# Kernel optimization log

Hardware: AMD Instinct MI355X
Metric: run time of the kernel (lower is better)

## Reference

```python
"""Two-layer interleaved hybrid decoder trunk (causal).

Layer 0 uses token mixer A (causal multi-scale pooling, PoolFormer style),
layer 1 uses token mixer B (MoBA block-sparse attention with learned block
choice, QK-norm and rotary). Every layer is a single pre-RMSNorm sub-layer whose
input projection also yields a SiLU gate path (Mamba-block style widening) that
multiplies the mixer output before the output projection.

Inputs:  x (BATCH, SEQ, D_MODEL) float32 plus per-layer weights.
Output:  (BATCH, SEQ, D_MODEL) float32 residual stream after DEPTH layers.
"""
import jax, jax.numpy as jnp
from jax import lax

D_MODEL = 1024
BATCH = 2
SEQ = 8192
DEPTH = 2

EXPAND = 2
D_INNER = EXPAND * D_MODEL
POOL_WINDOWS = (2, 4, 8, 16)
N_POOL_GROUPS = len(POOL_WINDOWS)
POOL_GROUP_DIM = D_INNER // N_POOL_GROUPS
HEAD_DIM = 128
N_HEADS = D_INNER // HEAD_DIM
MOBA_BLOCK = 256
MOBA_TOPK = 3
Q_CHUNK = 16
ROPE_THETA = 10000.0
EPS = 1e-6


def rms_norm(x, g):
    xf = x.astype(jnp.float32)
    y = xf * lax.rsqrt(jnp.mean(xf * xf, axis=-1, keepdims=True) + EPS)
    return (y * g.astype(jnp.float32)).astype(x.dtype)


def rope(x):
    S = x.shape[2]
    inv = ROPE_THETA ** (-jnp.arange(0, HEAD_DIM, 2, dtype=jnp.float32) / HEAD_DIM)
    ang = jnp.arange(S, dtype=jnp.float32)[:, None] * inv[None, :]
    cos, sin = jnp.cos(ang), jnp.sin(ang)
    xf = x.astype(jnp.float32)
    x1, x2 = xf[..., : HEAD_DIM // 2], xf[..., HEAD_DIM // 2:]
    out = jnp.concatenate([x1 * cos - x2 * sin, x2 * cos + x1 * sin], axis=-1)
    return out.astype(x.dtype)


def pool_mixer(u, w_pool, pool_scale):
    B, S, _ = u.shape
    uf = u.astype(jnp.float32).reshape(B, S, N_POOL_GROUPS, POOL_GROUP_DIM)
    cs = jnp.cumsum(uf, axis=1)
    pos = jnp.arange(1, S + 1, dtype=jnp.float32)
    outs = []
    for g, w in enumerate(POOL_WINDOWS):
        cg = cs[:, :, g]
        lag = jnp.pad(cg, ((0, 0), (w, 0), (0, 0)))[:, :S]
        cnt = jnp.minimum(pos, float(w))[None, :, None]
        outs.append((cg - lag) / cnt - uf[:, :, g])
    pooled = jnp.stack(outs, axis=2).astype(u.dtype)
    mixed = jnp.einsum('bsgc,gcd->bsgd', pooled, w_pool).reshape(B, S, D_INNER)
    return mixed * pool_scale


def pool_layer(x, norm_g, w_in, w_pool, pool_scale, w_out):
    h = rms_norm(x, norm_g)
    u, z = jnp.split(h @ w_in, 2, axis=-1)
    y = pool_mixer(u, w_pool, pool_scale) * jax.nn.silu(z)
    return x + y @ w_out


def moba_attention(q, k, v):
    B, H, S, dh = q.shape
    nb = -(-S // MOBA_BLOCK)
    pad = nb * MOBA_BLOCK - S
    kp = jnp.pad(k, ((0, 0), (0, 0), (0, pad), (0, 0)))
    vp = jnp.pad(v, ((0, 0), (0, 0), (0, pad), (0, 0)))
    kb = kp.reshape(B, H, nb, MOBA_BLOCK, dh)
    vb = vp.reshape(B, H, nb, MOBA_BLOCK, dh)
    k_mean = jnp.mean(kb.astype(jnp.float32), axis=3)

    q_blk = jnp.arange(S) // MOBA_BLOCK
    gate = jnp.einsum('bhsd,bhnd->bhsn', q.astype(jnp.float32), k_mean)
    past = jnp.arange(nb)[None, :] < q_blk[:, None]
    gate = jnp.where(past, gate, -jnp.inf)
    n_sel = min(MOBA_TOPK, nb)
    _, sel = lax.top_k(gate, n_sel)
    sel_valid = sel < q_blk[:, None]

    nc = S // Q_CHUNK

    def to_chunks(t):
        return jnp.moveaxis(t.reshape(B, H, nc, Q_CHUNK, *t.shape[3:]), 2, 0)

    scale = HEAD_DIM ** -0.5
    gather = jax.vmap(jax.vmap(lambda blocks, idx: blocks[idx]))

    def chunk_fn(args):
        c, qc, selc, validc = args
        start = c * Q_CHUNK
        own = start // MOBA_BLOCK
        k_own = lax.dynamic_slice_in_dim(kp, own * MOBA_BLOCK, MOBA_BLOCK, axis=2)
        v_own = lax.dynamic_slice_in_dim(vp, own * MOBA_BLOCK, MOBA_BLOCK, axis=2)
        q_pos = start + jnp.arange(Q_CHUNK)
        k_pos = own * MOBA_BLOCK + jnp.arange(MOBA_BLOCK)
        s_own = jnp.einsum('bhqd,bhkd->bhqk', qc, k_own).astype(jnp.float32) * scale
        s_own = jnp.where(k_pos[None, :] <= q_pos[:, None], s_own, -jnp.inf)
        k_sel = gather(kb, selc)
        v_sel = gather(vb, selc)
        s_sel = jnp.einsum('bhqd,bhqnkd->bhqnk', qc, k_sel).astype(jnp.float32) * scale
        s_sel = jnp.where(validc[..., None], s_sel, -jnp.inf)
        s = jnp.concatenate([s_own, s_sel.reshape(B, H, Q_CHUNK, n_sel * MOBA_BLOCK)], axis=-1)
        p = jax.nn.softmax(s, axis=-1).astype(v.dtype)
        p_own = p[..., :MOBA_BLOCK]
        p_sel = p[..., MOBA_BLOCK:].reshape(B, H, Q_CHUNK, n_sel, MOBA_BLOCK)
        return (jnp.einsum('bhqk,bhkd->bhqd', p_own, v_own)
                + jnp.einsum('bhqnk,bhqnkd->bhqd', p_sel, v_sel))

    out = lax.map(chunk_fn, (jnp.arange(nc), to_chunks(q), to_chunks(sel), to_chunks(sel_valid)))
    return jnp.moveaxis(out, 0, 2).reshape(B, H, S, dh)


def moba_layer(x, norm_g, w_in, q_norm, k_norm, w_out):
    B, S, _ = x.shape
    h = rms_norm(x, norm_g)
    q, k, v, z = jnp.split(h @ w_in, 4, axis=-1)

    def heads(t):
        return t.reshape(B, S, N_HEADS, HEAD_DIM).transpose(0, 2, 1, 3)

    q = rope(rms_norm(heads(q), q_norm))
    k = rope(rms_norm(heads(k), k_norm))
    v = heads(v)
    o = moba_attention(q, k, v).transpose(0, 2, 1, 3).reshape(B, S, D_INNER)
    return x + (o * jax.nn.silu(z)) @ w_out


def setup_inputs(seed: int = 0) -> dict:
    key = jax.random.key(seed)
    ks = jax.random.split(key, 12)
    f32 = jnp.float32
    nrm = jax.random.normal
    x = nrm(ks[0], (BATCH, SEQ, D_MODEL), f32)
    norm0 = 1.0 + 0.02 * nrm(ks[1], (D_MODEL,), f32)
    w_in0 = nrm(ks[2], (D_MODEL, 2 * D_INNER), f32) * D_MODEL ** -0.5
    w_pool0 = nrm(ks[3], (N_POOL_GROUPS, POOL_GROUP_DIM, POOL_GROUP_DIM), f32) * POOL_GROUP_DIM ** -0.5
    pool_scale0 = 1.0 + 0.02 * nrm(ks[4], (D_INNER,), f32)
    w_out0 = nrm(ks[5], (D_INNER, D_MODEL), f32) * D_INNER ** -0.5
    norm1 = 1.0 + 0.02 * nrm(ks[6], (D_MODEL,), f32)
    w_in1 = nrm(ks[7], (D_MODEL, 4 * D_INNER), f32) * D_MODEL ** -0.5
    q_norm1 = 1.0 + 0.02 * nrm(ks[8], (HEAD_DIM,), f32)
    k_norm1 = 1.0 + 0.02 * nrm(ks[9], (HEAD_DIM,), f32)
    w_out1 = nrm(ks[10], (D_INNER, D_MODEL), f32) * D_INNER ** -0.5
    return {"x": x,
            "norm0": norm0, "w_in0": w_in0, "w_pool0": w_pool0,
            "pool_scale0": pool_scale0, "w_out0": w_out0,
            "norm1": norm1, "w_in1": w_in1, "q_norm1": q_norm1,
            "k_norm1": k_norm1, "w_out1": w_out1}


def reference(x, norm0, w_in0, w_pool0, pool_scale0, w_out0,
              norm1, w_in1, q_norm1, k_norm1, w_out1):
    layers = (
        (pool_layer, (norm0, w_in0, w_pool0, pool_scale0, w_out0)),
        (moba_layer, (norm1, w_in1, q_norm1, k_norm1, w_out1)),
    )
    for i in range(DEPTH):
        layer_fn, params = layers[i]
        x = layer_fn(x, *params)
    return x
```

## Files before the change

### kernel.hip

```cpp
#include <hip/hip_runtime.h>
#include <hip/hip_cooperative_groups.h>
#include <cstdio>
#include <cstdint>
namespace cg = cooperative_groups;

#define LAS __attribute__((address_space(3)))
typedef unsigned short bf16_t;
typedef short bf16x8 __attribute__((ext_vector_type(8)));
typedef float f32x4 __attribute__((ext_vector_type(4)));
typedef float f32x2 __attribute__((ext_vector_type(2)));
typedef unsigned u32x4 __attribute__((ext_vector_type(4)));
typedef unsigned u32x2 __attribute__((ext_vector_type(2)));

constexpr int SEQ = 8192, NBATCH = 2, M = NBATCH * SEQ, D = 1024, DI = 2048, NH = 16, HD = 128, BLK = 256, NB = SEQ / BLK;
constexpr int NG = 4, HG = NH / NG, GW = HG * HD;
constexpr float EPS = 1e-6f;
constexpr float QSCALE = 0.08838834764831845f * 1.4426950408889634f;

constexpr size_t MiB = 1u << 20;
constexpr size_t WS_CTL = 0, CTL_BYTES = 65536;
constexpr size_t WS_BAR = 8192;
constexpr size_t WS_KMEAN = 1 * MiB;
constexpr size_t WS_SEL = 2 * MiB;
constexpr size_t WS_LPART = 3 * MiB;
// ... 313 lines not shown
#define WIN1 ((bf16_t*)(ws + WS_WIN1))
#define WOUT1 ((bf16_t*)(ws + WS_WOUT1))
#define H0 ((bf16_t*)(ws + WS_H0))
#define POOLED ((bf16_t*)(ws + WS_POOLED))
#define U ((bf16_t*)(ws + WS_U))
#define SZ0 ((bf16_t*)(ws + WS_SZ0))
#define H1 ((bf16_t*)(ws + WS_H1))
#define QG ((bf16_t*)(ws + WS_QG))
#define KG ((bf16_t*)(ws + WS_KG))
#define VG ((bf16_t*)(ws + WS_VG))
#define SZG ((bf16_t*)(ws + WS_SZG))
#define OPART ((bf16_t*)(ws + WS_OPART))
#define AT ((bf16_t*)(ws + WS_A))
#define KMEAN ((float*)(ws + WS_KMEAN))
#define SEL ((unsigned*)(ws + WS_SEL))
#define LPART ((float*)(ws + WS_LPART))
#define TAB ((f32x2*)(ws + WS_TAB))
#define LIST ((unsigned short*)(ws + WS_LIST))
#define CNT ((unsigned*)(ws + WS_CTL))
    const int lo = args.ph_lo, hi = args.ph_hi;
#define IN(k) (lo <= (k) && (k) < hi)
#define SYNC(k) do { if (IN(k) && IN((k) + 1) && args.coop) { if ((k) == 0) grid.sync(); else xcd_barrier(xbar); } } while (0)
    {
        if (IN(0) && (PH_MASK & 1)) {
            int tid = threadIdx.x; asm volatile("" : "+v"(tid)); const int lane = tid & 63, wave = __builtin_amdgcn_readfirstlane(tid >> 6); (void)lane; (void)wave;
            LAS float* scr = (LAS float*)(lds + wave * 16384);
            const int gw = bx * 8 + wave, NGW = G * 8;
            constexpr int I0 = (D / 64) * (2 * DI / 32), IP = (512 / 64) * (512 / 32), I1 = (DI / 64) * (D / 32), I2 = (D / 64) * (4 * DI / 32), I3 = I1;
            constexpr int NITEMS = I0 + 4 * IP + I1 + I2 + I3;
            for (int it = gw; it < NITEMS; it += NGW) {
                int r = it;
                if (r < I0) { transpose_item(w_in0, D, 2 * DI, WIN0, scr, r, lane); continue; } r -= I0;
                if (r < 4 * IP) { const int gp = r / IP; transpose_item(w_pool0 + (size_t)gp * 512 * 512, 512, 512, WP + (size_t)gp * 512 * 512, scr, r - gp * IP, lane); continue; } r -= 4 * IP;
                if (r < I1) { transpose_item(w_out0, DI, D, WOUT0, scr, r, lane); continue; } r -= I1;
                if (r < I2) { transpose_item(w_in1, D, 4 * DI, WIN1, scr, r, lane); continue; } r -= I2;
                transpose_item(w_out1, DI, D, WOUT1, scr, r, lane);
            }
            for (int idx = bx * NTHREADS + tid; idx < SEQ * 64; idx += G * NTHREADS) rope_entry(idx, TAB);
            for (int m = gw; m < M; m += NGW) rms_row(XIN + (size_t)m * D, norm0, H0 + (size_t)m * D, lane);
        }
        SYNC(0);
        if (IN(1) && (PH_MASK & 2)) {
            int tid = threadIdx.x; asm volatile("" : "+v"(tid)); const int lane = tid & 63, wave = __builtin_amdgcn_readfirstlane(tid >> 6); (void)lane; (void)wave;
            pg8::Gemm<D, D, D> g{H0, WIN0}; pg8::StaticOrder S; S.init(M, 2 * DI, G, bx);
            pg8::EpiSplit<DI, 8, 1> E{U, SZ0, U, U}; pg8::MapPlain<D, D> MP;
            pg8::gemm_phase(lds, g, S, MP, E);
        }
        SYNC(1);
        if (IN(2) && (PH_MASK & 4)) {
            int tid = threadIdx.x; asm volatile("" : "+v"(tid)); const int lane = tid & 63, wave = __builtin_amdgcn_readfirstlane(tid >> 6); (void)lane; (void)wave;
            const int cgp = tid & 255, hh = tid >> 8, col = cgp * 8, w = 2 << (cgp >> 6);
            for (int unit = bx; unit < M / 64; unit += G) {
                const int r0 = unit * 64 + hh * 32, p0 = r0 & (SEQ - 1);
                float sum[8];
#pragma unroll
                for (int e = 0; e < 8; ++e) sum[e] = 0.f;
                for (int i = 1; i < w; ++i) { if (p0 - i >= 0) { const u32x4 v = *(const u32x4*)(U + (size_t)(r0 - i) * DI + col);
                    sum[0] += bf_lo(v.x); sum[1] += bf_hi(v.x); sum[2] += bf_lo(v.y); sum[3] += bf_hi(v.y); sum[4] += bf_lo(v.z); sum[5] += bf_hi(v.z); sum[6] += bf_lo(v.w); sum[7] += bf_hi(v.w); } }
                for (int t = 0; t < 32; ++t) {
                    const int p = p0 + t; const u32x4 v = *(const u32x4*)(U + (size_t)(r0 + t) * DI + col);
                    float c[8] = {bf_lo(v.x), bf_hi(v.x), bf_lo(v.y), bf_hi(v.y), bf_lo(v.z), bf_hi(v.z), bf_lo(v.w), bf_hi(v.w)};
                    const float rc = 1.0f / (float)((p + 1) < w ? (p + 1) : w);
                    float o[8];
#pragma unroll
                    for (int e = 0; e < 8; ++e) { sum[e] += c[e]; o[e] = sum[e] * rc - c[e]; }
                    u32x4 wv; wv.x = cvt_pk_bf16(o[0], o[1]); wv.y = cvt_pk_bf16(o[2], o[3]); wv.z = cvt_pk_bf16(o[4], o[5]); wv.w = cvt_pk_bf16(o[6], o[7]);
                    *(u32x4*)(POOLED + (size_t)(r0 + t) * DI + col) = wv;
                    if (p - w + 1 >= 0) { const u32x4 q = *(const u32x4*)(U + (size_t)(r0 + t - w + 1) * DI + col);
                        sum[0] -= bf_lo(q.x); sum[1] -= bf_hi(q.x); sum[2] -= bf_lo(q.y); sum[3] -= bf_hi(q.y); sum[4] -= bf_lo(q.z); sum[5] -= bf_hi(q.z); sum[6] -= bf_lo(q.w); sum[7] -= bf_hi(q.w); }
                }
            }
        }
        SYNC(2);
        if (IN(3) && (PH_MASK & 8)) {
            int tid = threadIdx.x; asm volatile("" : "+v"(tid)); const int lane = tid & 63, wave = __builtin_amdgcn_readfirstlane(tid >> 6); (void)lane; (void)wave;
            pg8::Gemm<DI, 512, 512> g{POOLED, WP}; pg8::StaticOrder S; S.init(M, DI, G, bx);
            pg8::EpiGate E{U, SZ0, pool_scale0}; pg8::MapPool MP;
            pg8::gemm_phase(lds, g, S, MP, E);
        }
        SYNC(3);
        if (IN(4) && (PH_MASK & 16)) {
            int tid = threadIdx.x; asm volatile("" : "+v"(tid)); const int lane = tid & 63, wave = __builtin_amdgcn_readfirstlane(tid >> 6); (void)lane; (void)wave;
            pg8::Gemm<DI, DI, DI> g{U, WOUT0}; pg8::StaticOrder S; S.init(M, D, G, bx);
            pg8::EpiRes E{XIN, out}; pg8::MapPlain<DI, DI> MP;
            pg8::gemm_phase(lds, g, S, MP, E);
        }
        SYNC(4);
        if (IN(5) && (PH_MASK & 32)) {
            int tid = threadIdx.x; asm volatile("" : "+v"(tid)); const int lane = tid & 63, wave = __builtin_amdgcn_readfirstlane(tid >> 6); (void)lane; (void)wave;
            const int gw = bx * 8 + wave, NGW = G * 8;
            for (int m = gw; m < M; m += NGW) rms_row(out + (size_t)m * D, norm1, H1 + (size_t)m * D, lane);
        }
        SYNC(5);
#pragma unroll
        for (int g = 0; g < NG; ++g) {
            const int pb = 6 + 5 * g;
            if (IN(pb) && (PH_MASK & 64)) {
            int tid = threadIdx.x; asm volatile("" : "+v"(tid)); const int lane = tid & 63, wave = __builtin_amdgcn_readfirstlane(tid >> 6); (void)lane; (void)wave;
                pg8::Gemm<D, D, D> gm{H1, WIN1}; pg8::StaticOrder S; S.init(M, 4 * GW, G, bx);
                pg8::EpiSplit<GW, 2, 3> E{QG, KG, VG, SZG}; pg8::MapQkvz MP{g};
                pg8::gemm_phase(lds, gm, S, MP, E);
            }
            SYNC(pb);
            if (IN(pb + 1) && (PH_MASK & 128)) {
            int tid = threadIdx.x; asm volatile("" : "+v"(tid)); const int lane = tid & 63, wave = __builtin_amdgcn_readfirstlane(tid >> 6); (void)lane; (void)wave;
                LAS float* wsum = (LAS float*)lds;
                const int j8 = (lane & 7) * 8, rsub = lane >> 3;
                f32x4 gq[4], gk[4];
                gq[0] = *(const f32x4*)(q_norm1 + j8); gq[1] = *(const f32x4*)(q_norm1 + j8 + 4); gq[2] = *(const f32x4*)(q_norm1 + 64 + j8); gq[3] = *(const f32x4*)(q_norm1 + 68 + j8);
                gk[0] = *(const f32x4*)(k_norm1 + j8); gk[1] = *(const f32x4*)(k_norm1 + j8 + 4); gk[2] = *(const f32x4*)(k_norm1 + 64 + j8); gk[3] = *(const f32x4*)(k_norm1 + 68 + j8);
#pragma unroll 1
                for (int unit = bx; unit < 8 * NB; unit += G) {
                    const int bh = unit >> 5, n = unit & 31, b = bh >> 2, hl = bh & 3;
                    float ks[16];
#pragma unroll
                    for (int e = 0; e < 16; ++e) ks[e] = 0.f;
#pragma unroll 1
                    for (int hb = 0; hb < 2; ++hb) {
                    u32x4 ka[2], kc[2], qa[2], qc[2]; f32x4 tb[2][4];
#pragma unroll
                    for (int it = 0; it < 2; ++it) {
                        const int pos = n * BLK + wave * 32 + (hb * 2 + it) * 8 + rsub;
                        const size_t off = (size_t)(b * SEQ + pos) * GW + hl * HD + j8;
                        ka[it] = *(const u32x4*)(KG + off); kc[it] = *(const u32x4*)(KG + off + 64);
                        qa[it] = *(const u32x4*)(QG + off); qc[it] = *(const u32x4*)(QG + off + 64);
                        const f32x4* tp = (const f32x4*)(TAB + pos * 64 + j8);
                        tb[it][0] = tp[0]; tb[it][1] = tp[1]; tb[it][2] = tp[2]; tb[it][3] = tp[3];
                    }
#pragma unroll
                    for (int it = 0; it < 2; ++it) {
                        const int pos = n * BLK + wave * 32 + (hb * 2 + it) * 8 + rsub;
                        const size_t off = (size_t)(b * SEQ + pos) * GW + hl * HD + j8;
                        float cs[8], sn[8];
#pragma unroll
                        for (int e = 0; e < 4; ++e) { cs[2 * e] = tb[it][e].x; sn[2 * e] = tb[it][e].y; cs[2 * e + 1] = tb[it][e].z; sn[2 * e + 1] = tb[it][e].w; }
#pragma unroll
                        for (int which = 0; which < 2; ++which) {
                            const u32x4 va = which == 0 ? ka[it] : qa[it], vc = which == 0 ? kc[it] : qc[it];
                            float x1[8] = {bf_lo(va.x), bf_hi(va.x), bf_lo(va.y), bf_hi(va.y), bf_lo(va.z), bf_hi(va.z), bf_lo(va.w), bf_hi(va.w)};
                            float x2[8] = {bf_lo(vc.x), bf_hi(vc.x), bf_lo(vc.y), bf_hi(vc.y), bf_lo(vc.z), bf_hi(vc.z), bf_lo(vc.w), bf_hi(vc.w)};
                            float ss = 0.f;
#pragma unroll
                            for (int e = 0; e < 8; ++e) ss += x1[e] * x1[e] + x2[e] * x2[e];
                            ss += __shfl_xor(ss, 1); ss += __shfl_xor(ss, 2); ss += __shfl_xor(ss, 4);
                            const float rstd = (which == 0 ? 1.0f : QSCALE) / sqrtf(ss * (1.f / HD) + EPS);
                            float o1[8], o2[8];
#pragma unroll
                            for (int e = 0; e < 8; ++e) {
                                const float g1 = which == 0 ? gk[e >> 2][e & 3] : gq[e >> 2][e & 3], g2 = which == 0 ? gk[2 + (e >> 2)][e & 3] : gq[2 + (e >> 2)][e & 3];
                                const float y1 = x1[e] * rstd * g1, y2 = x2[e] * rstd * g2;
                                o1[e] = y1 * cs[e] - y2 * sn[e]; o2[e] = y2 * cs[e] + y1 * sn[e];
                                if (which == 0) { ks[e] += o1[e]; ks[8 + e] += o2[e]; }
                            }
                            u32x4 w1, w2;
                            w1.x = cvt_pk_bf16(o1[0], o1[1]); w1.y = cvt_pk_bf16(o1[2], o1[3]); w1.z = cvt_pk_bf16(o1[4], o1[5]); w1.w = cvt_pk_bf16(o1[6], o1[7]);
                            w2.x = cvt_pk_bf16(o2[0], o2[1]); w2.y = cvt_pk_bf16(o2[2], o2[3]); w2.z = cvt_pk_bf16(o2[4], o2[5]); w2.w = cvt_pk_bf16(o2[6], o2[7]);
                            bf16_t* dstp = which == 0 ? KG : QG;
                            *(u32x4*)(dstp + off) = w1; *(u32x4*)(dstp + off + 64) = w2;
                        }
                    }
                    }
#pragma unroll
                    for (int e = 0; e < 16; ++e) { float v = ks[e]; v += __shfl_xor(v, 8); v += __shfl_xor(v, 16); v += __shfl_xor(v, 32); ks[e] = v; }
                    if (lane < 8) {
#pragma unroll
                        for (int e = 0; e < 8; ++e) { wsum[wave * 128 + j8 + e] = ks[e]; wsum[wave * 128 + 64 + j8 + e] = ks[8 + e]; }
                    }
                    __syncthreads();
                    if (tid < 128) { float sv = 0.f;
#pragma unroll
                        for (int w8 = 0; w8 < 8; ++w8) sv += wsum[w8 * 128 + tid];
                        KMEAN[((size_t)(g * 8 + bh) * NB + n) * HD + tid] = sv * (1.f / BLK); }
                    __syncthreads();
                }
            }
            SYNC(pb + 1);
            if (IN(pb + 2) && (PH_MASK & 256)) {
            int tid = threadIdx.x; asm volatile("" : "+v"(tid)); const int lane = tid & 63, wave = __builtin_amdgcn_readfirstlane(tid >> 6); (void)lane; (void)wave;
                LAS float* km = (LAS float*)lds;
                LAS float* mv = (LAS float*)(lds + 16384);
                LAS int* mi = (LAS int*)(lds + 16384 + 3072);
                LAS unsigned* lcnt = (LAS unsigned*)(lds + 16384 + 6144);
                LAS unsigned* lbase = lcnt + 32;
                if (tid < 32) lcnt[tid] = 0u;
                __syncthreads();
#pragma unroll 1
                for (int unit = bx; unit < 8 * NB; unit += G) {
                    const int bh = unit >> 5, qb = unit & 31, b = bh >> 2, hl = bh & 3;
                    const int qi = tid & 255, hf = tid >> 8;
                    const int s = qb * BLK + qi; const size_t mrow = (size_t)b * SEQ + s;
                    if (qb > 0) {
                        u32x4 qv[16];
#pragma unroll
                        for (int c = 0; c < 16; ++c) qv[c] = *(const u32x4*)(QG + mrow * GW + hl * HD + c * 8);
                        for (int c = tid; c < qb * 32; c += NTHREADS) *(LAS f32x4*)(km + c * 4) = *(const f32x4*)(KMEAN + (size_t)(g * 8 + bh) * NB * HD + c * 4);
                        __syncthreads();
                        float v0 = -INFINITY, v1 = -INFINITY, v2 = -INFINITY; int i0 = 255, i1 = 255, i2 = 255;
#pragma unroll 1
                        for (int n = hf; n < qb; n += 2) {
                            float acc = 0.f;
#pragma unroll
                            for (int c = 0; c < 16; ++c) { const f32x4 ka = *(const LAS f32x4*)(km + n * 128 + c * 8), kb = *(const LAS f32x4*)(km + n * 128 + c * 8 + 4);
                                acc += bf_lo(qv[c].x) * ka.x + bf_hi(qv[c].x) * ka.y + bf_lo(qv[c].y) * ka.z + bf_hi(qv[c].y) * ka.w + bf_lo(qv[c].z) * kb.x + bf_hi(qv[c].z) * kb.y + bf_lo(qv[c].w) * kb.z + bf_hi(qv[c].w) * kb.w; }
                            if (acc > v0) { v2 = v1; i2 = i1; v1 = v0; i1 = i0; v0 = acc; i0 = n; }
                            else if (acc > v1) { v2 = v1; i2 = i1; v1 = acc; i1 = n; }
                            else if (acc > v2) { v2 = acc; i2 = n; }
                        }
                        if (hf == 1) { mv[qi * 3] = v0; mv[qi * 3 + 1] = v1; mv[qi * 3 + 2] = v2; mi[qi * 3] = i0; mi[qi * 3 + 1] = i1; mi[qi * 3 + 2] = i2; }
                        __syncthreads();
                        unsigned rk0 = 0, rk1 = 0, rk2 = 0;
                        if (hf == 0) {
#pragma unroll
                            for (int e = 0; e < 3; ++e) { const float acc = mv[qi * 3 + e]; const int n = mi[qi * 3 + e];
                                if (n < 255) {
                                    const bool g0 = acc > v0 || (acc == v0 && n < i0), g1 = acc > v1 || (acc == v1 && n < i1), g2 = acc > v2 || (acc == v2 && n < i2);
                                    if (g0) { v2 = v1; i2 = i1; v1 = v0; i1 = i0; v0 = acc; i0 = n; }
                                    else if (g1) { v2 = v1; i2 = i1; v1 = acc; i1 = n; }
                                    else if (g2) { v2 = acc; i2 = n; }
                                } }
                            SEL[mrow * NH + g * HG + hl] = (unsigned)i0 | ((unsigned)i1 << 8) | ((unsigned)i2 << 16);
                            if (i0 < 255) rk0 = atomicAdd((unsigned*)&lcnt[i0], 1u);
                            if (i1 < 255) rk1 = atomicAdd((unsigned*)&lcnt[i1], 1u);
                            if (i2 < 255) rk2 = atomicAdd((unsigned*)&lcnt[i2], 1u);
                        }
                        __syncthreads();
                        if (tid < 32) { const unsigned c = lcnt[tid]; lbase[tid] = c ? atomicAdd(&CNT[g * 256 + bh * NB + tid], c) : 0u; lcnt[tid] = 0u; }
                        __syncthreads();
                        if (hf == 0) {
                            if (i0 < 255) LIST[(size_t)(bh * NB + i0) * SEQ + lbase[i0] + rk0] = (unsigned short)(s | (0 << 13));
                            if (i1 < 255) LIST[(size_t)(bh * NB + i1) * SEQ + lbase[i1] + rk1] = (unsigned short)(s | (1 << 13));
                            if (i2 < 255) LIST[(size_t)(bh * NB + i2) * SEQ + lbase[i2] + rk2] = (unsigned short)(s | (2 << 13));
                        }
                        __syncthreads();
                    } else if (hf == 0) {
                        SEL[mrow * NH + g * HG + hl] = 0x00ffffffu;
                    }
                }
            }
            SYNC(pb + 2);
            if (IN(pb + 3) && (PH_MASK & 512)) {
            int tid = threadIdx.x; asm volatile("" : "+v"(tid)); const int lane = tid & 63, wave = __builtin_amdgcn_readfirstlane(tid >> 6); (void)lane; (void)wave;
                LAS unsigned char* Ks = lds;
                LAS unsigned char* Vt = lds + 256 * 272;
                LAS int* pre = (LAS int*)(lds + 256 * 272 + 128 * 528);
                LAS float* red = (LAS float*)(lds + 256 * 272 + 128 * 528 + 2048);
                {
                    float mq = 0.f, mk = 0.f;
                    if (tid < 128) { mq = fabsf(q_norm1[tid]); mk = fabsf(k_norm1[tid]); }
#pragma unroll
                    for (int o = 1; o < 64; o <<= 1) { mq = fmaxf(mq, __shfl_xor(mq, o)); mk = fmaxf(mk, __shfl_xor(mk, o)); }
                    if (lane == 0) { red[wave * 2] = mq; red[wave * 2 + 1] = mk; }
                    if (tid < 256) pre[tid + 1] = 1 + (int)((CNT[g * 256 + tid] + 255u) >> 8);
                    if (tid == 0) pre[0] = 0;
                    __syncthreads();
                    if (tid == 0) { int a = 0; for (int i = 1; i <= 256; ++i) { a += pre[i]; pre[i] = a; } }
                    __syncthreads();
                }
                const float MSH = 128.0f * QSCALE * fmaxf(red[0], red[2]) * fmaxf(red[1], red[3]) * 1.02f;
                const int total = pre[256];
                const int fr = lane & 15, fq = lane >> 4;
                const int istart = (int)(((long)total * bx) / G), iend = (int)(((long)total * (bx + 1)) / G);
                int cur_li = -1;
#pragma unroll 1
                for (int item = istart; item < iend; ++item) {
                    int loi = 0, hii = 256;
                    while (hii - loi > 1) { const int mid = (loi + hii) >> 1; if (pre[mid] <= item) loi = mid; else hii = mid; }
                    const int li = loi, c = item - pre[li], bh = li >> 5, n = li & 31, b = bh >> 2, hl = bh & 3;
                    const int cnt = (int)CNT[g * 256 + li];
                    const size_t rowbase = (size_t)b * SEQ;
                    const bool restage = (li != cur_li); cur_li = li;
                    if (restage) {
                    __syncthreads();
                    for (int cc = tid; cc < 256 * 16; cc += NTHREADS) { const int r = cc >> 4, c16 = cc & 15;
                        *(LAS u32x4*)(Ks + r * 272 + c16 * 16) = *(const u32x4*)(KG + (rowbase + n * BLK + r) * GW + hl * HD + c16 * 8); }
                    for (int task = tid; task < 1024; task += NTHREADS) {
                        const int a = (task & 15) | ((task >> 5) & 3) << 4, cch = ((task >> 4) & 1) | ((task >> 7) << 1);
                        u32x4 v[4];
#pragma unroll
                        for (int kk = 0; kk < 4; ++kk) v[kk] = *(const u32x4*)(VG + (rowbase + n * BLK + a * 4 + kk) * GW + hl * HD + cch * 8);
#pragma unroll
                        for (int e = 0; e < 4; ++e) {
                            const unsigned w0 = e == 0 ? v[0].x : e == 1 ? v[0].y : e == 2 ? v[0].z : v[0].w, w1 = e == 0 ? v[1].x : e == 1 ? v[1].y : e == 2 ? v[1].z : v[1].w;
                            const unsigned w2 = e == 0 ? v[2].x : e == 1 ? v[2].y : e == 2 ? v[2].z : v[2].w, w3 = e == 0 ? v[3].x : e == 1 ? v[3].y : e == 2 ? v[3].z : v[3].w;
                            u32x2 lo2, hi2;
                            lo2.x = (w0 & 0xffffu) | (w1 << 16); lo2.y = (w2 & 0xffffu) | (w3 << 16);
                            hi2.x = (w0 >> 16) | (w1 & 0xffff0000u); hi2.y = (w2 >> 16) | (w3 & 0xffff0000u);
                            *(LAS u32x2*)(Vt + (cch * 8 + 2 * e) * 528 + a * 8) = lo2;
                            *(LAS u32x2*)(Vt + (cch * 8 + 2 * e + 1) * 528 + a * 8) = hi2;
                        }
                    }
                    }
                    int qpos[2], qslot[2]; bool qok[2];
                    bf16x8 qf[2][4];
#pragma unroll
                    for (int t = 0; t < 2; ++t) {
                        const int ridx = wave * 32 + t * 16 + fr;
                        if (c == 0) { qpos[t] = n * BLK + ridx; qslot[t] = 3; qok[t] = true; }
                        else { const int lidx = (c - 1) * 256 + ridx; qok[t] = lidx < cnt; const unsigned e = LIST[(size_t)li * SEQ + (qok[t] ? lidx : 0)]; qpos[t] = e & 8191; qslot[t] = e >> 13; }
                        const bf16_t* qp = QG + (rowbase + qpos[t]) * GW + hl * HD + fq * 8;
#pragma unroll
                        for (int ks = 0; ks < 4; ++ks) qf[t][ks] = *(const bf16x8*)(qp + ks * 32);
                    }
                    if (restage) __syncthreads();
                    f32x4 oacc[2][8]; float lsum[2] = {0.f, 0.f};
#pragma unroll
                    for (int t = 0; t < 2; ++t)
#pragma unroll
                        for (int dt = 0; dt < 8; ++dt) oacc[t][dt] = (f32x4){0.f, 0.f, 0.f, 0.f};
                    const int qrel0 = qpos[0] - n * BLK, qrel1 = qpos[1] - n * BLK;
#pragma unroll 1
                    for (int kg = 0; kg < 8; ++kg) {
                        f32x4 sacc[2][2];
#pragma unroll
                        for (int kt = 0; kt < 2; ++kt) { sacc[kt][0] = (f32x4){0.f, 0.f, 0.f, 0.f}; sacc[kt][1] = (f32x4){0.f, 0.f, 0.f, 0.f};
#pragma unroll
                            for (int ks = 0; ks < 4; ++ks) { const bf16x8 kf = *(const LAS bf16x8*)(Ks + (kg * 32 + kt * 16 + fr) * 272 + ks * 64 + fq * 16);
                                sacc[kt][0] = __builtin_amdgcn_mfma_f32_16x16x32_bf16(kf, qf[0][ks], sacc[kt][0], 0, 0, 0);
                                sacc[kt][1] = __builtin_amdgcn_mfma_f32_16x16x32_bf16(kf, qf[1][ks], sacc[kt][1], 0, 0, 0); } }
                        bf16x8 pb[2];
#pragma unroll
                        for (int t = 0; t < 2; ++t) {
                            float p[8];
#pragma unroll
                            for (int kt = 0; kt < 2; ++kt)
#pragma unroll
                                for (int j = 0; j < 4; ++j) { float pv = __builtin_amdgcn_exp2f(sacc[kt][t][j] - MSH);
                                    if (c == 0) { const int key = kg * 32 + kt * 16 + fq * 4 + j; if (key > (t == 0 ? qrel0 : qrel1)) pv = 0.f; }
                                    p[kt * 4 + j] = pv; lsum[t] += pv; }
                            u32x4 w; w.x = cvt_pk_bf16(p[0], p[1]); w.y = cvt_pk_bf16(p[2], p[3]); w.z = cvt_pk_bf16(p[4], p[5]); w.w = cvt_pk_bf16(p[6], p[7]);
                            pb[t] = __builtin_bit_cast(bf16x8, w);
                        }
#pragma unroll
                        for (int dt = 0; dt < 8; ++dt) {
                            const u32x2 va = *(const LAS u32x2*)(Vt + (dt * 16 + fr) * 528 + kg * 64 + fq * 8), vb = *(const LAS u32x2*)(Vt + (dt * 16 + fr) * 528 + kg * 64 + 32 + fq * 8);
                            u32x4 vv; vv.x = va.x; vv.y = va.y; vv.z = vb.x; vv.w = vb.y; const bf16x8 vf = __builtin_bit_cast(bf16x8, vv);
                            oacc[0][dt] = __builtin_amdgcn_mfma_f32_16x16x32_bf16(vf, pb[0], oacc[0][dt], 0, 0, 0);
                            oacc[1][dt] = __builtin_amdgcn_mfma_f32_16x16x32_bf16(vf, pb[1], oacc[1][dt], 0, 0, 0);
                        }
                    }
#pragma unroll
                    for (int t = 0; t < 2; ++t) {
                        float l = lsum[t]; l += __shfl_xor(l, 16); l += __shfl_xor(l, 32);
                        if (qok[t]) {
                            const size_t pair = (rowbase + qpos[t]) * HG + hl;
                            bf16_t* op = OPART + (pair * 4 + qslot[t]) * HD + fq * 4;
#pragma unroll
                            for (int dt = 0; dt < 8; ++dt) { u32x2 w; w.x = cvt_pk_bf16(oacc[t][dt][0], oacc[t][dt][1]); w.y = cvt_pk_bf16(oacc[t][dt][2], oacc[t][dt][3]); *(u32x2*)(op + dt * 16) = w; }
                            if (fq == 0) LPART[pair * 4 + qslot[t]] = l;
                        }
                    }
                }
            }
            SYNC(pb + 3);
            if (IN(pb + 4) && (PH_MASK & 1024)) {
            int tid = threadIdx.x; asm volatile("" : "+v"(tid)); const int lane = tid & 63, wave = __builtin_amdgcn_readfirstlane(tid >> 6); (void)lane; (void)wave;
                for (int idx = bx * NTHREADS + tid; idx < M * HG * 16; idx += G * NTHREADS) {
                    const int pair = idx >> 4, ch = idx & 15, m = pair >> 2, hl = pair & 3;
                    const unsigned sel = SEL[(size_t)m * NH + g * HG + hl];
                    float o[8]; float l = LPART[(size_t)pair * 4 + 3];
                    { const u32x4 v = *(const u32x4*)(OPART + ((size_t)pair * 4 + 3) * HD + ch * 8);
                      o[0] = bf_lo(v.x); o[1] = bf_hi(v.x); o[2] = bf_lo(v.y); o[3] = bf_hi(v.y); o[4] = bf_lo(v.z); o[5] = bf_hi(v.z); o[6] = bf_lo(v.w); o[7] = bf_hi(v.w); }
#pragma unroll
                    for (int e = 0; e < 3; ++e) if (((sel >> (8 * e)) & 0xffu) != 0xffu) {
                        const u32x4 v = *(const u32x4*)(OPART + ((size_t)pair * 4 + e) * HD + ch * 8); l += LPART[(size_t)pair * 4 + e];
                        o[0] += bf_lo(v.x); o[1] += bf_hi(v.x); o[2] += bf_lo(v.y); o[3] += bf_hi(v.y); o[4] += bf_lo(v.z); o[5] += bf_hi(v.z); o[6] += bf_lo(v.w); o[7] += bf_hi(v.w); }
                    const float rl = 1.0f / l;
                    const u32x4 z = *(const u32x4*)(SZG + (size_t)m * GW + hl * HD + ch * 8);
                    u32x4 w; w.x = cvt_pk_bf16(o[0] * rl * bf_lo(z.x), o[1] * rl * bf_hi(z.x)); w.y = cvt_pk_bf16(o[2] * rl * bf_lo(z.y), o[3] * rl * bf_hi(z.y));
                    w.z = cvt_pk_bf16(o[4] * rl * bf_lo(z.z), o[5] * rl * bf_hi(z.z)); w.w = cvt_pk_bf16(o[6] * rl * bf_lo(z.w), o[7] * rl * bf_hi(z.w));
                    *(u32x4*)(AT + (size_t)m * DI + g * GW + hl * HD + ch * 8) = w;
                }
            }
            SYNC(pb + 4);
        }
        if (IN(6 + 5 * NG) && (PH_MASK & 2048)) {
            int tid = threadIdx.x; asm volatile("" : "+v"(tid)); const int lane = tid & 63, wave = __builtin_amdgcn_readfirstlane(tid >> 6); (void)lane; (void)wave;
            pg8::Gemm<DI, DI, DI> gm{AT, WOUT1}; pg8::StaticOrder S; S.init(M, D, G, bx);
            pg8::EpiRes E{out, out}; pg8::MapPlain<DI, DI> MP;
            pg8::gemm_phase(lds, gm, S, MP, E);
        }
    }
}

constexpr int NPHASES = 6 + 5 * NG + 1;

extern "C" void kernel_launch(void* const* d_in, const int* in_sizes, int n_in, void* d_out, int out_size, void* d_ws, size_t ws_size, hipStream_t stream) {
    static int grid = 0;
    if (grid == 0) {
        int dev = 0, cus = 0, per_cu = 0;
        hipGetDevice(&dev);
        hipDeviceGetAttribute(&cus, hipDeviceAttributeMultiprocessorCount, dev);
        hipFuncSetAttribute((const void*)mega_fwd, hipFuncAttributeMaxDynamicSharedMemorySize, LDS_BYTES);
        hipOccupancyMaxActiveBlocksPerMultiprocessor(&per_cu, (const void*)mega_fwd, NTHREADS, LDS_BYTES);
        if (per_cu < 1) { fprintf(stderr, "kernel_launch: occupancy query says %d blocks per CU\n", per_cu); per_cu = 1; }
        grid = cus;
        if (ws_size < WS_END) fprintf(stderr, "kernel_launch: workspace too small: %zu < %zu\n", ws_size, (size_t)WS_END);
    }
    hipMemsetAsync((char*)d_ws + WS_CTL, 0, CTL_BYTES, stream);
    Args a{};
    for (int i = 0; i < 11; ++i) a.in[i] = (const float*)d_in[i];
    a.out = (float*)d_out; a.ws = (unsigned char*)d_ws; a.pad = 0;
#if defined(MK_PER_PHASE)
    for (int ph = 0; ph < NPHASES; ++ph) { a.ph_lo = ph; a.ph_hi = ph + 1; a.coop = 0; hipLaunchKernelGGL(mega_fwd, dim3(grid), dim3(NTHREADS), LDS_BYTES, stream, a); }
#else
    a.ph_lo = 0; a.ph_hi = NPHASES; a.coop = 1;
    void* kargs[] = {&a};
    hipError_t e = hipLaunchCooperativeKernel((const void*)mega_fwd, dim3(grid), dim3(NTHREADS), kargs, LDS_BYTES, stream);
    if (e != hipSuccess) fprintf(stderr, "cooperative launch failed: %s (grid %d)\n", hipGetErrorString(e), grid);
#endif
}
```

Baseline: 1.381 ms.

## Restructure MoBA attention inner loop: causal skip, prefetch, MFMA row sums

Reworks the block-attention inner loop. In the diagonal (c==0) block each wave now stops at its own key group instead of looping over all eight, skipping key groups that are fully masked. K fragments are double-buffered across iterations and V fragments are loaded up front, with scheduling barriers so LDS reads overlap MFMA work. The softmax shift is folded into the score accumulator's initial value, masking is applied only on the diagonal group, and the row sum comes from an extra MFMA against a ones vector instead of scalar adds and cross-lane shuffles. The costs are higher register pressure and a row sum computed from bf16-rounded probabilities.

```diff
diff --git a/kernel.hip b/kernel.hip
--- a/kernel.hip
+++ b/kernel.hip
@@ -639,45 +639,77 @@
                         for (int ks = 0; ks < 4; ++ks) qf[t][ks] = *(const bf16x8*)(qp + ks * 32);
                     }
                     if (restage) __syncthreads();
-                    f32x4 oacc[2][8]; float lsum[2] = {0.f, 0.f};
-#pragma unroll
-                    for (int t = 0; t < 2; ++t)
-#pragma unroll
-                        for (int dt = 0; dt < 8; ++dt) oacc[t][dt] = (f32x4){0.f, 0.f, 0.f, 0.f};
+                    f32x4 oacc[2][8], lacc[2];
+#pragma unroll
+                    for (int t = 0; t < 2; ++t) { lacc[t] = (f32x4){0.f, 0.f, 0.f, 0.f};
+#pragma unroll
+                        for (int dt = 0; dt < 8; ++dt) oacc[t][dt] = (f32x4){0.f, 0.f, 0.f, 0.f}; }
                     const int qrel0 = qpos[0] - n * BLK, qrel1 = qpos[1] - n * BLK;
+                    const int kg_end = (c == 0) ? wave + 1 : 8;
+                    const bf16x8 ones = {0x3F80, 0x3F80, 0x3F80, 0x3F80, 0x3F80, 0x3F80, 0x3F80, 0x3F80};
+                    bf16x8 kf[2][4];
+#pragma unroll
+                    for (int kt = 0; kt < 2; ++kt)
+#pragma unroll
+                        for (int ks = 0; ks < 4; ++ks) kf[kt][ks] = *(const LAS bf16x8*)(Ks + (kt * 16 + fr) * 272 + ks * 64 + fq * 16);
 #pragma unroll 1
-                    for (int kg = 0; kg < 8; ++kg) {
+                    for (int kg = 0; kg < kg_end; ++kg) {
+                        u32x2 va[8], vb[8];
+#pragma unroll
+                        for (int dt = 0; dt < 8; ++dt) { va[dt] = *(const LAS u32x2*)(Vt + (dt * 16 + fr) * 528 + kg * 64 + fq * 8); vb[dt] = *(const LAS u32x2*)(Vt + (dt * 16 + fr) * 528 + kg * 64 + 32 + fq * 8); }
+                        __builtin_amdgcn_sched_barrier(0);
                         f32x4 sacc[2][2];
 #pragma unroll
-                        for (int kt = 0; kt < 2; ++kt) { sacc[kt][0] = (f32x4){0.f, 0.f, 0.f, 0.f}; sacc[kt][1] = (f32x4){0.f, 0.f, 0.f, 0.f};
-#pragma unroll
-                            for (int ks = 0; ks < 4; ++ks) { const bf16x8 kf = *(const LAS bf16x8*)(Ks + (kg * 32 + kt * 16 + fr) * 272 + ks * 64 + fq * 16);
-                                sacc[kt][0] = __builtin_amdgcn_mfma_f32_16x16x32_bf16(kf, qf[0][ks], sacc[kt][0], 0, 0, 0);
-                                sacc[kt][1] = __builtin_amdgcn_mfma_f32_16x16x32_bf16(kf, qf[1][ks], sacc[kt][1], 0, 0, 0); } }
+                        for (int kt = 0; kt < 2; ++kt) { sacc[kt][0] = (f32x4){-MSH, -MSH, -MSH, -MSH}; sacc[kt][1] = (f32x4){-MSH, -MSH, -MSH, -MSH}; }
+#pragma unroll
+                        for (int ks = 0; ks < 4; ++ks)
+#pragma unroll
+                            for (int kt = 0; kt < 2; ++kt) {
+                                sacc[kt][0] = __builtin_amdgcn_mfma_f32_16x16x32_bf16(kf[kt][ks], qf[0][ks], sacc[kt][0], 0, 0, 0);
+                                sacc[kt][1] = __builtin_amdgcn_mfma_f32_16x16x32_bf16(kf[kt][ks], qf[1][ks], sacc[kt][1], 0, 0, 0); }
+                        __builtin_amdgcn_sched_barrier(0);
+                        if (kg + 1 < kg_end) {
+#pragma unroll
+                            for (int kt = 0; kt < 2; ++kt)
+#pragma unroll
+                                for (int ks = 0; ks < 4; ++ks) kf[kt][ks] = *(const LAS bf16x8*)(Ks + ((kg + 1) * 32 + kt * 16 + fr) * 272 + ks * 64 + fq * 16);
+                        }
                         bf16x8 pb[2];
-#pragma unroll
-                        for (int t = 0; t < 2; ++t) {
-                            float p[8];
-#pragma unroll
-                            for (int kt = 0; kt < 2; ++kt)
-#pragma unroll
-                                for (int j = 0; j < 4; ++j) { float pv = __builtin_amdgcn_exp2f(sacc[kt][t][j] - MSH);
-                                    if (c == 0) { const int key = kg * 32 + kt * 16 + fq * 4 + j; if (key > (t == 0 ? qrel0 : qrel1)) pv = 0.f; }
-                                    p[kt * 4 + j] = pv; lsum[t] += pv; }
-                            u32x4 w; w.x = cvt_pk_bf16(p[0], p[1]); w.y = cvt_pk_bf16(p[2], p[3]); w.z = cvt_pk_bf16(p[4], p[5]); w.w = cvt_pk_bf16(p[6], p[7]);
-                            pb[t] = __builtin_bit_cast(bf16x8, w);
-                        }
+                        if (c == 0 && kg == wave) {
+#pragma unroll
+                            for (int t = 0; t < 2; ++t) {
+                                float p[8];
+#pragma unroll
+                                for (int kt = 0; kt < 2; ++kt)
+#pragma unroll
+                                    for (int j = 0; j < 4; ++j) { float pv = __builtin_amdgcn_exp2f(sacc[kt][t][j]);
+                                        const int key = kg * 32 + kt * 16 + fq * 4 + j; if (key > (t == 0 ? qrel0 : qrel1)) pv = 0.f;
+                                        p[kt * 4 + j] = pv; }
+                                u32x4 w; w.x = cvt_pk_bf16(p[0], p[1]); w.y = cvt_pk_bf16(p[2], p[3]); w.z = cvt_pk_bf16(p[4], p[5]); w.w = cvt_pk_bf16(p[6], p[7]);
+                                pb[t] = __builtin_bit_cast(bf16x8, w);
+                            }
+                        } else {
+#pragma unroll
+                            for (int t = 0; t < 2; ++t) {
+                                u32x4 w;
+                                w.x = cvt_pk_bf16(__builtin_amdgcn_exp2f(sacc[0][t][0]), __builtin_amdgcn_exp2f(sacc[0][t][1])); w.y = cvt_pk_bf16(__builtin_amdgcn_exp2f(sacc[0][t][2]), __builtin_amdgcn_exp2f(sacc[0][t][3]));
+                                w.z = cvt_pk_bf16(__builtin_amdgcn_exp2f(sacc[1][t][0]), __builtin_amdgcn_exp2f(sacc[1][t][1])); w.w = cvt_pk_bf16(__builtin_amdgcn_exp2f(sacc[1][t][2]), __builtin_amdgcn_exp2f(sacc[1][t][3]));
+                                pb[t] = __builtin_bit_cast(bf16x8, w);
+                            }
+                        }
+                        __builtin_amdgcn_sched_barrier(0);
+                        lacc[0] = __builtin_amdgcn_mfma_f32_16x16x32_bf16(ones, pb[0], lacc[0], 0, 0, 0);
+                        lacc[1] = __builtin_amdgcn_mfma_f32_16x16x32_bf16(ones, pb[1], lacc[1], 0, 0, 0);
 #pragma unroll
                         for (int dt = 0; dt < 8; ++dt) {
-                            const u32x2 va = *(const LAS u32x2*)(Vt + (dt * 16 + fr) * 528 + kg * 64 + fq * 8), vb = *(const LAS u32x2*)(Vt + (dt * 16 + fr) * 528 + kg * 64 + 32 + fq * 8);
-                            u32x4 vv; vv.x = va.x; vv.y = va.y; vv.z = vb.x; vv.w = vb.y; const bf16x8 vf = __builtin_bit_cast(bf16x8, vv);
+                            u32x4 vv; vv.x = va[dt].x; vv.y = va[dt].y; vv.z = vb[dt].x; vv.w = vb[dt].y; const bf16x8 vf = __builtin_bit_cast(bf16x8, vv);
                             oacc[0][dt] = __builtin_amdgcn_mfma_f32_16x16x32_bf16(vf, pb[0], oacc[0][dt], 0, 0, 0);
                             oacc[1][dt] = __builtin_amdgcn_mfma_f32_16x16x32_bf16(vf, pb[1], oacc[1][dt], 0, 0, 0);
                         }
                     }
 #pragma unroll
                     for (int t = 0; t < 2; ++t) {
-                        float l = lsum[t]; l += __shfl_xor(l, 16); l += __shfl_xor(l, 32);
+                        const float l = lacc[t][0];
                         if (qok[t]) {
                             const size_t pair = (rowbase + qpos[t]) * HG + hl;
                             bf16_t* op = OPART + (pair * 4 + qslot[t]) * HD + fq * 4;
```

New measurement: 1.298 ms. -6.0%, faster.
